# Kernel optimization log

Measured on AMD Instinct MI355X. Metric: run time of the kernel, lower is better.

Reference implementation:

```python
"""Hybrid decoder trunk: two Hymba-style parallel-head-group layers.

Each layer: pre-RMSNorm -> ONE combined input projection whose columns are
partitioned between (A) a sliding-window grouped-query attention head group
(window 128, QK-norm, T5 relative-position bias shared across layers, learned
per-head attention sinks, banded 128-query blocks) and (B) a Mamba-2 SSD head
group (depthwise causal conv on x/B/C, grouped B/C, chunked scan, gated
RMSNorm with SiLU(z)). Head-group outputs are concatenated and mapped by ONE
output projection into the residual stream. Then pre-RMSNorm -> dense
squared-ReLU MLP (4 * D_MODEL) -> residual.

Inputs: x (BATCH, SEQ, D_MODEL) float32 plus per-layer parameters stacked on a
leading DEPTH axis and one shared relative-position bias table (32, 8).
Output: (BATCH, SEQ, D_MODEL).
"""
import math
import jax, jax.numpy as jnp
from jax import lax

D_MODEL = 1024
BATCH = 8
SEQ = 2048
DEPTH = 2

HEAD_DIM = 64
N_Q_HEADS = 8
N_KV_HEADS = 2
WINDOW = 128
BLOCK = 128
N_BUCKETS = 32
MAX_DISTANCE = 128
SSM_HEADS = 8
SSM_HEAD_DIM = 64
SSM_GROUPS = 2
SSM_STATE = 128
CONV_WIDTH = 4
CHUNK = 128
D_FF = 4 * D_MODEL

D_ATTN = N_Q_HEADS * HEAD_DIM
D_KV = N_KV_HEADS * HEAD_DIM
D_SSM = SSM_HEADS * SSM_HEAD_DIM
D_BC = SSM_GROUPS * SSM_STATE
D_CONV = D_SSM + 2 * D_BC
D_MIX = D_ATTN + D_SSM
D_IN = D_ATTN + 2 * D_KV + D_SSM + D_CONV + SSM_HEADS
SPLITS = [D_ATTN, D_ATTN + D_KV, D_ATTN + 2 * D_KV, D_ATTN + 2 * D_KV + D_SSM,
          D_ATTN + 2 * D_KV + D_SSM + D_CONV]
EPS = 1e-6


def rms_norm(x, g):
    xf = x.astype(jnp.float32)
    y = xf * lax.rsqrt(jnp.mean(jnp.square(xf), axis=-1, keepdims=True) + EPS)
    return (y * g.astype(jnp.float32)).astype(x.dtype)


def t5_causal_bucket(dist):
    max_exact = N_BUCKETS // 2
    d_f = jnp.maximum(dist, 1).astype(jnp.float32)
    large = max_exact + (jnp.log(d_f / max_exact) / math.log(MAX_DISTANCE / max_exact)
                         * (N_BUCKETS - max_exact)).astype(jnp.int32)
    large = jnp.minimum(large, N_BUCKETS - 1)
    return jnp.where(dist < max_exact, dist, large)


def band_bias_and_mask(rel_bias, n_blocks):
    qi = jnp.arange(BLOCK)[:, None]
    kj = jnp.arange(2 * BLOCK)[None, :]
    dist = qi + BLOCK - kj
    in_window = (dist >= 0) & (dist < WINDOW)
    bucket = t5_causal_bucket(jnp.clip(dist, 0, None))
    bias = jnp.transpose(rel_bias[bucket], (2, 0, 1))
    key_pos = jnp.arange(n_blocks)[:, None] * BLOCK + kj - BLOCK
    mask = in_window[None] & (key_pos >= 0)[:, None, :]
    return bias, mask


def sliding_window_attention(q, k, v, q_gain, k_gain, sinks, bias, mask):
    b, s = q.shape[:2]
    nb = s // BLOCK
    g = N_Q_HEADS // N_KV_HEADS
    q = rms_norm(q.reshape(b, s, N_Q_HEADS, HEAD_DIM), q_gain)
    k = rms_norm(k.reshape(b, s, N_KV_HEADS, HEAD_DIM), k_gain)
    v = v.reshape(b, s, N_KV_HEADS, HEAD_DIM)
    qb = q.reshape(b, nb, BLOCK, N_KV_HEADS, g, HEAD_DIM)

    def band(t):
        t = t.reshape(b, nb, BLOCK, N_KV_HEADS, HEAD_DIM)
        prev = jnp.pad(t, ((0, 0), (1, 0), (0, 0), (0, 0), (0, 0)))[:, :-1]
        return jnp.concatenate([prev, t], axis=2)

    kb, vb = band(k), band(v)
    scores = jnp.einsum('bnqhgd,bnkhd->bnhgqk', qb, kb).astype(jnp.float32) * (HEAD_DIM ** -0.5)
    scores = scores + bias.reshape(N_KV_HEADS, g, BLOCK, 2 * BLOCK).astype(jnp.float32)
    scores = jnp.where(mask[None, :, None, None], scores, -jnp.inf)
    sink = jnp.broadcast_to(sinks.reshape(N_KV_HEADS, g, 1, 1).astype(jnp.float32),
                            scores.shape[:-1] + (1,))
    probs = jax.nn.softmax(jnp.concatenate([scores, sink], axis=-1), axis=-1)[..., :-1]
    out = jnp.einsum('bnhgqk,bnkhd->bnqhgd', probs.astype(v.dtype), vb)
    return out.reshape(b, s, D_ATTN)


def causal_depthwise_conv(u, w, bias):
    out = lax.conv_general_dilated(u, w[:, None, :], window_strides=(1,),
                                   padding=[(CONV_WIDTH - 1, 0)],
                                   dimension_numbers=('NWC', 'WIO', 'NWC'),
                                   feature_group_count=u.shape[-1])
    return out + bias


def ssd_mixer(z, xbc, dt_raw, conv_w, conv_b, dt_bias, a_log, d_skip, norm_g):
    f32 = jnp.float32
    b, s = z.shape[:2]
    nc = s // CHUNK
    r = SSM_HEADS // SSM_GROUPS
    xbc = jax.nn.silu(causal_depthwise_conv(xbc, conv_w, conv_b))
    xs, bm, cm = jnp.split(xbc, [D_SSM, D_SSM + D_BC], axis=-1)
    xs = xs.astype(f32).reshape(b, nc, CHUNK, SSM_GROUPS, r, SSM_HEAD_DIM)
    bm = bm.astype(f32).reshape(b, nc, CHUNK, SSM_GROUPS, SSM_STATE)
    cm = cm.astype(f32).reshape(b, nc, CHUNK, SSM_GROUPS, SSM_STATE)
    dt = jax.nn.softplus(dt_raw.astype(f32) + dt_bias.astype(f32)).reshape(b, nc, CHUNK, SSM_GROUPS, r)
    a = -jnp.exp(a_log.astype(f32)).reshape(SSM_GROUPS, r)
    a_cs = jnp.cumsum(dt * a, axis=2)
    xdt = xs * dt[..., None]
    li = jnp.arange(CHUNK)
    causal = (li[:, None] >= li[None, :])[:, :, None, None]
    seg = a_cs[:, :, :, None] - a_cs[:, :, None, :]
    decay = jnp.exp(jnp.where(causal, seg, -jnp.inf))
    cb = jnp.einsum('bclgn,bcsgn->bclsg', cm, bm)
    y_diag = jnp.einsum('bclsgr,bcsgrp->bclgrp', cb[..., None] * decay, xdt)
    decay_to_end = jnp.exp(a_cs[:, :, -1:] - a_cs)
    states = jnp.einsum('bclgn,bclgr,bclgrp->bcgrpn', bm, decay_to_end, xdt)
    chunk_decay = jnp.exp(a_cs[:, :, -1])

    def step(h, inp):
        st, dec = inp
        return h * dec[..., None, None] + st, h

    h0 = jnp.zeros((b, SSM_GROUPS, r, SSM_HEAD_DIM, SSM_STATE), f32)
    _, prev = lax.scan(step, h0, (jnp.moveaxis(states, 1, 0), jnp.moveaxis(chunk_decay, 1, 0)))
    prev = jnp.moveaxis(prev, 0, 1)
    y_off = jnp.einsum('bclgn,bcgrpn,bclgr->bclgrp', cm, prev, jnp.exp(a_cs))
    y = y_diag + y_off + xs * d_skip.astype(f32).reshape(SSM_GROUPS, r)[:, :, None]
    y = y.reshape(b, s, D_SSM) * jax.nn.silu(z.astype(f32))
    yg = y.reshape(b, s, SSM_GROUPS, D_SSM // SSM_GROUPS)
    yg = yg * lax.rsqrt(jnp.mean(jnp.square(yg), axis=-1, keepdims=True) + EPS)
    y = yg.reshape(b, s, D_SSM) * norm_g.astype(f32)
    return y.astype(z.dtype)


def setup_inputs(seed: int = 0) -> dict:
    key = jax.random.key(seed)
    ks = jax.random.split(key, 20)
    nrm = jax.random.normal
    dt0 = jnp.exp(jax.random.uniform(ks[9], (DEPTH, SSM_HEADS), minval=math.log(1e-3), maxval=math.log(1e-1)))
    return {
        "x": nrm(ks[0], (BATCH, SEQ, D_MODEL), jnp.float32),
        "mix_norm_g": 1.0 + 0.01 * nrm(ks[1], (DEPTH, D_MODEL), jnp.float32),
        "w_in": nrm(ks[2], (DEPTH, D_MODEL, D_IN), jnp.float32) * D_MODEL ** -0.5,
        "q_gain": 1.0 + 0.01 * nrm(ks[3], (DEPTH, HEAD_DIM), jnp.float32),
        "k_gain": 1.0 + 0.01 * nrm(ks[4], (DEPTH, HEAD_DIM), jnp.float32),
        "sinks": 0.5 * nrm(ks[5], (DEPTH, N_Q_HEADS), jnp.float32),
        "rel_bias": 0.1 * nrm(ks[6], (N_BUCKETS, N_Q_HEADS), jnp.float32),
        "conv_w": nrm(ks[7], (DEPTH, CONV_WIDTH, D_CONV), jnp.float32) * CONV_WIDTH ** -0.5,
        "conv_b": 0.01 * nrm(ks[8], (DEPTH, D_CONV), jnp.float32),
        "dt_bias": dt0 + jnp.log(-jnp.expm1(-dt0)),
        "a_log": jnp.log(jax.random.uniform(ks[10], (DEPTH, SSM_HEADS), minval=1.0, maxval=16.0)),
        "d_skip": 1.0 + 0.01 * nrm(ks[11], (DEPTH, SSM_HEADS), jnp.float32),
        "ssm_norm_g": 1.0 + 0.01 * nrm(ks[12], (DEPTH, D_SSM), jnp.float32),
        "w_out": nrm(ks[13], (DEPTH, D_MIX, D_MODEL), jnp.float32) * D_MIX ** -0.5,
        "mlp_norm_g": 1.0 + 0.01 * nrm(ks[14], (DEPTH, D_MODEL), jnp.float32),
        "w_up": nrm(ks[15], (DEPTH, D_MODEL, D_FF), jnp.float32) * D_MODEL ** -0.5,
        "w_down": nrm(ks[16], (DEPTH, D_FF, D_MODEL), jnp.float32) * D_FF ** -0.5,
    }


def reference(x, mix_norm_g, w_in, q_gain, k_gain, sinks, rel_bias, conv_w, conv_b,
              dt_bias, a_log, d_skip, ssm_norm_g, w_out, mlp_norm_g, w_up, w_down):
    bias, mask = band_bias_and_mask(rel_bias, x.shape[1] // BLOCK)
    for l in range(DEPTH):
        h = rms_norm(x, mix_norm_g[l])
        proj = h @ w_in[l]
        q, k, v, z, xbc, dt_raw = jnp.split(proj, SPLITS, axis=-1)
        attn = sliding_window_attention(q, k, v, q_gain[l], k_gain[l], sinks[l], bias, mask)
        ssm = ssd_mixer(z, xbc, dt_raw, conv_w[l], conv_b[l], dt_bias[l], a_log[l],
                        d_skip[l], ssm_norm_g[l])
        x = x + jnp.concatenate([attn, ssm], axis=-1) @ w_out[l]
        h = rms_norm(x, mlp_norm_g[l])
        x = x + jnp.square(jax.nn.relu(h @ w_up[l])) @ w_down[l]
    return x
```

## Files before the change

kernel.hip:

```cpp
#include <hip/hip_runtime.h>
#include <cstdio>
#include <cstdint>
#define PROBE_REP 0


namespace pg8 {
#define PG8_LAS __attribute__((address_space(3)))
#define PG8_GAS __attribute__((address_space(1)))
typedef unsigned short bf16_t;
typedef short bf16x8 __attribute__((ext_vector_type(8)));
typedef float f32x4 __attribute__((ext_vector_type(4)));
typedef unsigned u32x4 __attribute__((ext_vector_type(4)));
constexpr int BM = 256, BK = 64, HALF = 128, HTB = HALF * BK * 2  , STAGE_BYTES = 8 * HTB, NXCD = 8, WGM = 8;

__host__ __device__ __forceinline__ int lds_byte(int r, int c) { const int st = (r >> 4) * 2 + (c >> 5), rr = r & 15, cc = c & 31, ob = rr * 64 + cc * 2; return st * 1024 + (ob ^ (((ob >> 9) & 1) << 5)); }
__host__ __device__ __forceinline__ void stage_rc(int b, int& R, int& C) { const int st = b / 1024, sb = b % 1024, swz = sb ^ (((sb >> 9) & 1) << 5); R = (st >> 1) * 16 + swz / 64; C = (st & 1) * 32 + (swz % 64) / 2; }
__host__ __device__ __forceinline__ int perm32(int rho) { const int n = rho >> 4, i = rho & 15; return 8 * (i >> 2) + 4 * n + (i & 3); }

struct Unit { int pm, pn; };
struct Gemm { const PG8_GAS bf16_t* A; const PG8_GAS bf16_t* Bt; int M, N, K, lda; };

struct StaticOrder {
    int nM, nN, nwg, G, c;
    __host__ __device__ void init(int M, int N, int G_, int c_) { nM = M / BM; nN = N / BM; nwg = nM * nN; G = G_; c = c_; }
// ... 223 lines not shown
#undef PG8_WAIT_V
#undef PG8_WAIT_L
#undef PG8_BAR
#undef PG8_SCHED
}
}

constexpr int NWAVES = 8, NTHREADS = NWAVES * 64;
constexpr int BATCH = 8, SEQ = 2048, D = 1024, M = BATCH * SEQ, FF = 4096, DEPTH = 2;
constexpr int D_IN = 2312, NPROJ = 2560, PP = pg8::PROJ_PITCH;
constexpr int CQ = 0, CZ = 512, CK = 1024, CV = 1152, CX = 1280, CBM = 1792, CCM = 2048;
constexpr float EPS = 1e-6f;
constexpr int GRID = 256, NGRP = 8, GRP = GRID / NGRP;

constexpr size_t MiB = 1u << 20;
constexpr size_t WS_CTL = 0, CTL_ZERO_BYTES = 1 * MiB;
constexpr size_t WS_SSQ = 1 * MiB;
constexpr size_t WS_DTRAW = 2 * MiB;
constexpr size_t WS_ACS = 2 * MiB + 512 * 1024, WS_CHDEC = 3 * MiB;
constexpr size_t WS_WIN = 4 * MiB, WS_WOUT = 14 * MiB, WS_WUP = 18 * MiB, WS_WDOWN = 34 * MiB;
constexpr size_t WS_XB = 50 * MiB;
constexpr size_t WS_BATCH0 = 82 * MiB, BATCH_STRIDE = 20 * MiB;
constexpr size_t BO_PROJ = 0;
constexpr size_t BO_STATES = 9 * MiB;
constexpr size_t BO_PREV = 13 * MiB;
constexpr size_t BO_YPART = 15 * MiB;
constexpr size_t BO_CC = 19 * MiB;
constexpr size_t BO_HID = 0;
constexpr size_t WS_END = WS_BATCH0 + BATCH * BATCH_STRIDE;
static_assert(WS_END <= 256 * MiB, "d_ws map");
constexpr int CW_BAR = 4096, CW_GRP = 16384, GRP_BAR_STRIDE = 4096;

constexpr int RING_OFF = 0, RING_BYTES = 131072;
constexpr int LDSCTL_OFF = RING_BYTES, MISC_OFF = LDSCTL_OFF + 320, RSTD_OFF = LDSCTL_OFF + 512, PTR_OFF = RSTD_OFF + 4096;
constexpr int LDS_BYTES = 147456;
static_assert(PTR_OFF + 512 <= LDS_BYTES, "LDS map");

#define GAS __attribute__((address_space(1)))
#define LAS __attribute__((address_space(3)))
typedef unsigned short bf16;
typedef unsigned v4u __attribute__((ext_vector_type(4)));
typedef unsigned v2u __attribute__((ext_vector_type(2)));
typedef float f32x4 __attribute__((ext_vector_type(4)));
#define LDS_WAIT() asm volatile("s_waitcnt lgkmcnt(0)" ::: "memory")
#define VM_WAIT() asm volatile("s_waitcnt vmcnt(0)" ::: "memory")
__device__ __forceinline__ unsigned f2bf(float f) { unsigned u = __builtin_bit_cast(unsigned, f); return (u + 0x7fffu + ((u >> 16) & 1u)) >> 16; }
__device__ __forceinline__ unsigned pk2(float lo, float hi) { return f2bf(lo) | (f2bf(hi) << 16); }
__device__ __forceinline__ float bflo(unsigned w) { return __uint_as_float(w << 16); }
__device__ __forceinline__ float bfhi(unsigned w) { return __uint_as_float(w & 0xffff0000u); }
__device__ __forceinline__ float silu_f(float v) { return v / (1.f + expf(-v)); }
__device__ __forceinline__ float softplus_f(float v) { return fmaxf(v, 0.f) + log1pf(expf(-fabsf(v))); }

#define XB_TMO      128
#define XB_XCNT(j)  (256  + 64 * (j))
#define XB_XSUB(j)  (1280 + 64 * (j))
#define XB_XGEN(j)  (2304 + 64 * (j))
#define XB_TOP      3328
#define XB_TOPGEN   3392
#define XCD_BAR_WORDS 3456
#define XB_SPIN_CAP (1u << 22)
__device__ __forceinline__ unsigned xb_ld(unsigned* p)              { return __hip_atomic_load(p, __ATOMIC_RELAXED, __HIP_MEMORY_SCOPE_AGENT); }
__device__ __forceinline__ unsigned xb_add(unsigned* p, unsigned v) { return __hip_atomic_fetch_add(p, v, __ATOMIC_RELAXED, __HIP_MEMORY_SCOPE_AGENT); }
__device__ __forceinline__ unsigned xb_xcc_id() { return (unsigned)__builtin_amdgcn_s_getreg((3 << 11) | 20) & 0xFu; }
#define XB_SPIN(cond, bar) do { unsigned _sp = 0; while (cond) { __builtin_amdgcn_s_sleep(1); \
    if ((++_sp & 255u) == 0u) { if (xb_ld(&(bar)[XB_TMO])) break; if (_sp > XB_SPIN_CAP) { atomicAdd(&(bar)[XB_TMO], 1u); break; } } } } while (0)
struct XcdBarrier { unsigned* bar; unsigned x; unsigned total; volatile LAS unsigned* st; };
__device__ __forceinline__ XcdBarrier xcd_barrier_post(unsigned* bar, volatile LAS unsigned* st, unsigned total) {
    XcdBarrier b; b.bar = bar; b.x = xb_xcc_id(); b.total = total; b.st = st;
    if (threadIdx.x == 0) (void)xb_add(&bar[XB_XCNT(b.x)], 1u);
// ... 147 lines not shown
        const f32x4 a = p[0], b = p[1];
        float s = (a.x + a.y) + (a.z + a.w) + (b.x + b.y) + (b.z + b.w);
        s += shx(s, 1, F.lane);
        if (h == 0) tab[i * 256 + r] = 1.0f / sqrtf(s * (1.0f / D) + EPS);
    }
    LDS_WAIT(); __syncthreads();
}
__device__ __forceinline__ int t5_bucket(int d) {
    if (d < 16) return d;
    return 16 + (d >= 19) + (d >= 21) + (d >= 24) + (d >= 27) + (d >= 31) + (d >= 35) + (d >= 40) + (d >= 46) + (d >= 52) + (d >= 59) + (d >= 67) + (d >= 77) + (d >= 87) + (d >= 99) + (d >= 113);
}
__device__ __forceinline__ void ld8(const GAS bf16* p, float (&v)[8]) {
    const v4u w = *(const GAS v4u*)p;
    v[0] = bflo(w.x); v[1] = bfhi(w.x); v[2] = bflo(w.y); v[3] = bfhi(w.y); v[4] = bflo(w.z); v[5] = bfhi(w.z); v[6] = bflo(w.w); v[7] = bfhi(w.w);
}
typedef short bf16x8_t __attribute__((ext_vector_type(8)));
typedef float f32x16 __attribute__((ext_vector_type(16)));
constexpr float LOG2E = 1.4426950408889634f;
__device__ __forceinline__ unsigned pkbf(float lo, float hi) { return pg8::cvt_pk_bf16(lo, hi); }
__device__ __forceinline__ int crow32(int i, int hh) { return (i & 3) + 8 * (i >> 2) + 4 * hh; }
__device__ __forceinline__ float silu_fast(float v) { return v * __builtin_amdgcn_rcpf(1.0f + __builtin_amdgcn_exp2f(-v * LOG2E)); }
__device__ __forceinline__ void unpk8(const v4u w, float (&v)[8]) {
    v[0] = bflo(w.x); v[1] = bfhi(w.x); v[2] = bflo(w.y); v[3] = bfhi(w.y); v[4] = bflo(w.z); v[5] = bfhi(w.z); v[6] = bflo(w.w); v[7] = bfhi(w.w);
}

typedef short v4i16_t __attribute__((ext_vector_type(4)));
template <int RH, int RSEC> __device__ __forceinline__ bf16x8_t tr_frag(const LAS unsigned char* img, int stride, int rbase, int cbase, int lane) {
    const LAS unsigned char* p = img + (rbase + RH * (lane >> 5) + ((lane & 15) >> 2)) * stride + (cbase + 16 * ((lane >> 4) & 1) + 4 * (lane & 3)) * 2;
    const v4i16_t a = __builtin_amdgcn_ds_read_tr16_b64_v4i16((LAS v4i16_t*)p), b = __builtin_amdgcn_ds_read_tr16_b64_v4i16((LAS v4i16_t*)(p + RSEC * stride));
    return (bf16x8_t){a[0], a[1], a[2], a[3], b[0], b[1], b[2], b[3]};
}
constexpr int AT_KS = 0, AT_KSTRIDE = 144, AT_VT = 36864, AT_VSTRIDE = 192, AT_BIAS = AT_VT + 256 * AT_VSTRIDE;
constexpr int AT_BN = 192, AT_END = AT_BIAS + 4 * AT_BN * 4;
static_assert(AT_END <= RING_BYTES, "attention LDS");
__device__ __forceinline__ void attn_fast(Frame& F, int L, bool dummy = false) {
    GAS bf16* PROJ = (GAS bf16*)FB(BO_PROJ);
    const GAS float* qg = FIN(I_QG) + L * 64; const GAS float* kg = FIN(I_KG) + L * 64; const GAS float* sinks = FIN(I_SINK) + L * 8; const GAS float* rel_bias = FIN(I_RELB);
    LAS unsigned char* Ks = F.lds + AT_KS; LAS unsigned char* Vt = F.lds + AT_VT; LAS float* biasR = (LAS float*)(F.lds + AT_BIAS);
    const int tid = F.tid, lane = F.lane, wave = F.wave, q = lane & 31, hh = lane >> 5;
    const int unit = F.li, kvh = unit >> 4, qb = unit & 15, m0 = qb * 128;
    const int gi = wave >> 1, qh = wave & 1, hq = kvh * 4 + gi;
    v4u qraw[2][4];
#pragma unroll
    for (int s = 0; s < 2; ++s)
#pragma unroll
        for (int d0 = 0; d0 < 4; ++d0) qraw[s][d0] = *(const GAS v4u*)(PROJ + (size_t)(m0 + 64 * qh + 32 * s + q) * PP + CQ + hq * 64 + d0 * 16 + hh * 8);
    v4u kwv[4], vwv[4];
#pragma unroll
    for (int i = 0; i < 4; ++i) { const int c = tid + NTHREADS * i, key = c >> 3, part = c & 7; const bool valid = (qb > 0) || (key >= 128); const unsigned msk = valid ? 0xffffffffu : 0u;
        const GAS bf16* kp = PROJ + (size_t)(valid ? m0 + key - 128 : 0) * PP + CK + kvh * 64 + part * 8;
        v4u a_ = *(const GAS v4u*)kp, b_ = *(const GAS v4u*)(kp + (CV - CK));
        a_.x &= msk; a_.y &= msk; a_.z &= msk; a_.w &= msk; b_.x &= msk; b_.y &= msk; b_.z &= msk; b_.w &= msk; kwv[i] = a_; vwv[i] = b_; }
    const f32x4 kg0 = *(const GAS f32x4*)(kg + (tid & 7) * 8), kg1 = *(const GAS f32x4*)(kg + (tid & 7) * 8 + 4);
    f32x4 qgv[4][2];
#pragma unroll
    for (int d0 = 0; d0 < 4; ++d0) { qgv[d0][0] = *(const GAS f32x4*)(qg + d0 * 16 + hh * 8); qgv[d0][1] = *(const GAS f32x4*)(qg + d0 * 16 + hh * 8 + 4); }
    const float sinkv = sinks[hq];
    float bent[2];
#pragma unroll
    for (int k = 0; k < 2; ++k) { const int x = tid + NTHREADS * k, g_ = x / AT_BN, xx = x - g_ * AT_BN; const bool ok = (x < 4 * AT_BN) && (xx >= 32) && (xx < 160);
        const float v = rel_bias[t5_bucket(ok ? 159 - xx : 0) * 8 + kvh * 4 + (ok ? g_ : 0)]; bent[k] = ok ? v * LOG2E : 0.f; }
    __syncthreads();
    biasR[tid] = bent[0]; if (tid + NTHREADS < 4 * AT_BN) biasR[tid + NTHREADS] = bent[1];
#pragma unroll
    for (int i = 0; i < 4; ++i) {
        const int c = tid + NTHREADS * i, key = c >> 3, part = c & 7;
        const v4u kw = kwv[i], vw = vwv[i];
// ... 93 lines not shown
}
__device__ __forceinline__ void convw_load(ConvW8& W, const GAS float* cw, const GAS float* cb) {
#pragma unroll
    for (int k = 0; k < 4; ++k) { W.w[k][0] = *(const GAS f32x4*)(cw + k * 1024); W.w[k][1] = *(const GAS f32x4*)(cw + k * 1024 + 4); }
    W.b[0] = *(const GAS f32x4*)cb; W.b[1] = *(const GAS f32x4*)(cb + 4);
}
__device__ __forceinline__ void convw_load(ConvW4& W, const GAS float* cw, const GAS float* cb) {
#pragma unroll
    for (int k = 0; k < 4; ++k) W.w[k] = *(const GAS f32x4*)(cw + k * 1024);
    W.b = *(const GAS f32x4*)cb;
}
template <int NR> __device__ __forceinline__ void conv_row(const Raw8<NR>& R, const ConvW8& W, int r, float (&out)[8]) {
    float acc[8];
#pragma unroll
    for (int e = 0; e < 8; ++e) acc[e] = W.b[e >> 2][e & 3];
#pragma unroll
    for (int k = 0; k < 4; ++k) { float u[8]; unpk8(R.u[r + k], u);
#pragma unroll
        for (int e = 0; e < 8; ++e) acc[e] += W.w[k][e >> 2][e & 3] * u[e]; }
#pragma unroll
    for (int e = 0; e < 8; ++e) out[e] = silu_fast(acc[e]);
}
template <int NR> __device__ __forceinline__ void conv_row(const Raw4<NR>& R, const ConvW4& W, int r, float (&out)[4]) {
    float acc[4];
#pragma unroll
    for (int e = 0; e < 4; ++e) acc[e] = W.b[e];
#pragma unroll
    for (int k = 0; k < 4; ++k) { const v2u x = R.u[r + k]; const float u[4] = {bflo(x.x), bfhi(x.x), bflo(x.y), bfhi(x.y)};
#pragma unroll
        for (int e = 0; e < 4; ++e) acc[e] += W.w[k][e] * u[e]; }
#pragma unroll
    for (int e = 0; e < 4; ++e) out[e] = silu_fast(acc[e]);
}
constexpr int S1_BSTR = 320, S1_XSTR = 576, S1_BMT = 0, S1_XW = 128 * S1_BSTR, S1_DT = S1_XW + 128 * S1_XSTR, S1_ACS = S1_DT + 2048, S1_WT = S1_ACS + 2048, S1_END = S1_WT + 64;
static_assert(S1_END <= RING_BYTES, "SSD part 1 LDS");
__device__ __forceinline__ void ssd_states(Frame& F, int L) {
    const GAS bf16* PROJ = (const GAS bf16*)FB(BO_PROJ);
    const GAS float* conv_w = FIN(I_CONVW) + (size_t)L * 4 * 1024; const GAS float* conv_b = FIN(I_CONVB) + L * 1024;
    const GAS float* dt_bias = FIN(I_DTB) + L * 8; const GAS float* a_log = FIN(I_ALOG) + L * 8;
    const GAS float* DTRAW = (const GAS float*)FWS(WS_DTRAW) + (size_t)F.b * SEQ * 8; GAS float* ACS = (GAS float*)FWS(WS_ACS) + (size_t)F.b * SEQ * 8;
    GAS float* DTV = (GAS float*)FWS(WS_DTV) + (size_t)F.b * SEQ * 8; GAS float* CHDEC = (GAS float*)FWS(WS_CHDEC) + F.b * 128;
    GAS float* STATES = (GAS float*)FB(BO_STATES);
    LAS unsigned char* BmT = F.lds + S1_BMT; LAS unsigned char* XW = F.lds + S1_XW;
    LAS float* dt_l = (LAS float*)(F.lds + S1_DT); LAS float* acs_l = (LAS float*)(F.lds + S1_ACS); LAS float* wt = (LAS float*)(F.lds + S1_WT);
    const int wave = F.wave, unit = F.li, c = unit >> 1, g = unit & 1, m0 = c * 128;
    int tid = F.tid; asm volatile("" : "+v"(tid));
    int lane = tid & 63, q = lane & 31, hh = lane >> 5;
    const int xcg = tid & 31, xl0 = (tid >> 5) * 8, xcol = CX + g * 256 + xcg * 8;
    const int bcg = tid & 15, bl0 = (tid >> 4) * 4, bcol = CBM + g * 128 + bcg * 8;
    Raw8<8> xr; ConvW8 xw; Raw8<4> br; ConvW8 bw;
    conv_load(xr, PROJ, m0, c, xl0, xcol); convw_load(xw, conv_w + (xcol - CX), conv_b + (xcol - CX));
    conv_load(br, PROJ, m0, c, bl0, bcol); convw_load(bw, conv_w + (bcol - CX), conv_b + (bcol - CX));
    const int ar = tid >> 7, al = tid & 127, ahead = 4 * g + ar;
    const float dtraw = DTRAW[(size_t)(m0 + al) * 8 + ahead], dtb = dt_bias[ahead], alog = a_log[ahead];
    __syncthreads();
    { const float dtv = softplus_f(dtraw + dtb);
      float v = dtv * (-expf(alog));
#pragma unroll
      for (int o = 1; o < 64; o <<= 1) { const float t = shup(v, o, lane); if (lane >= o) v += t; }
      if (lane == 63) wt[wave] = v;
      LDS_WAIT(); __syncthreads();
      if (wave & 1) v += wt[wave - 1];
      dt_l[tid] = dtv; acs_l[tid] = v; ACS[(size_t)(m0 + al) * 8 + ahead] = v; DTV[(size_t)(m0 + al) * 8 + ahead] = dtv;
      if (al == 127) CHDEC[c * 8 + ahead] = expf(v); }
#pragma unroll
    for (int r = 0; r < 4; ++r) { float o[8]; conv_row(br, bw, r, o);
        v4u pk; pk.x = pkbf(o[0], o[1]); pk.y = pkbf(o[2], o[3]); pk.z = pkbf(o[4], o[5]); pk.w = pkbf(o[6], o[7]);
        *(LAS v4u*)(BmT + (bl0 + r) * S1_BSTR + bcg * 16) = pk; }
    LDS_WAIT(); __syncthreads();
    { const int r4 = xcg >> 3; const float aend = acs_l[r4 * 128 + 127];
#pragma unroll
      for (int r = 0; r < 8; ++r) { float o[8]; conv_row(xr, xw, r, o); const int l = xl0 + r;
          const float sc = dt_l[r4 * 128 + l] * __builtin_amdgcn_exp2f((aend - acs_l[r4 * 128 + l]) * LOG2E);
          v4u pk; pk.x = pkbf(o[0] * sc, o[1] * sc); pk.y = pkbf(o[2] * sc, o[3] * sc); pk.z = pkbf(o[4] * sc, o[5] * sc); pk.w = pkbf(o[6] * sc, o[7] * sc);
          *(LAS v4u*)(XW + l * S1_XSTR + xcg * 16) = pk; } }
    LDS_WAIT(); __syncthreads();
    asm volatile("" : "+v"(tid)); lane = tid & 63; q = lane & 31; hh = lane >> 5;
    { const int r4 = wave >> 1, nt0 = (wave & 1) * 2, head = 4 * g + r4;
      f32x16 St[2][2] = {{{}, {}}, {{}, {}}};
#pragma unroll
      for (int ks = 0; ks < 8; ++ks) { bf16x8_t af[2], bfr[2];
#pragma unroll
          for (int pt = 0; pt < 2; ++pt) af[pt] = tr_frag<8, 4>(XW, S1_XSTR, 16 * ks, r4 * 64 + 32 * pt, lane);
#pragma unroll
          for (int nn = 0; nn < 2; ++nn) bfr[nn] = tr_frag<8, 4>(BmT, S1_BSTR, 16 * ks, 32 * (nt0 + nn), lane);
#pragma unroll
          for (int pt = 0; pt < 2; ++pt)
#pragma unroll
              for (int nn = 0; nn < 2; ++nn) St[pt][nn] = __builtin_amdgcn_mfma_f32_32x32x16_bf16(af[pt], bfr[nn], St[pt][nn], 0, 0, 0); }
      GAS float* sp = STATES + ((size_t)c * 8 + head) * 8192 + 32 * nt0 + q;
#pragma unroll
      for (int pt = 0; pt < 2; ++pt)
#pragma unroll
          for (int nn = 0; nn < 2; ++nn)
#pragma unroll
              for (int e = 0; e < 16; ++e) sp[(32 * pt + crow32(e, hh)) * 128 + 32 * nn] = St[pt][nn][e]; }
}
__device__ __forceinline__ void ssd_scan(Frame& F, int L) {
    const GAS float* STATES = (const GAS float*)FB(BO_STATES); const GAS float* CHDEC = (const GAS float*)FWS(WS_CHDEC) + F.b * 128; GAS bf16* PREV = (GAS bf16*)FB(BO_PREV);
    for (int idx = F.li * NTHREADS + F.tid; idx < 8 * 64 * 32; idx += GRP * NTHREADS) {
        const int n4 = idx & 31, p = (idx >> 5) & 63, head = idx >> 11;
        f32x4 s[16]; float dec[16];
#pragma unroll
        for (int c = 0; c < 16; ++c) { const size_t o = ((size_t)c * 8 + head) * 8192 + p * 128 + 4 * n4; s[c] = *(const GAS f32x4*)(STATES + o); dec[c] = CHDEC[c * 8 + head]; }
        f32x4 h = {0.f, 0.f, 0.f, 0.f};
#pragma unroll
        for (int c = 0; c < 16; ++c) { const size_t o = ((size_t)c * 8 + head) * 8192 + p * 128 + 4 * n4;
            v2u w; w.x = pkbf(h.x, h.y); w.y = pkbf(h.z, h.w); *(GAS v2u*)(PREV + o) = w;
            h = h * dec[c] + s[c]; }
    }
}
constexpr int S3_XSTR = 320, S3_CM = 0, S3_BM = 34816, S3_XD = 0, S3_PV = 128 * S3_XSTR, S3_PVH = 64 * SD_ROW, S3_Z = S3_PV + 2 * S3_PVH;
constexpr int S3_DT = S3_Z + 128 * SD_ROW, S3_ACS = S3_DT + 2048, S3_RSS = S3_ACS + 2048, S3_NG = S3_RSS + 2048, S3_END = S3_NG + 1024;
static_assert(S3_BM + 34816 <= S3_DT && S3_END <= RING_BYTES && 128 * 528 <= S3_DT, "SSD part 3 LDS");
__device__ __forceinline__ void ssd_out(Frame& F, int L, bool dummy = false) {
    GAS bf16* PROJ = (GAS bf16*)FB(BO_PROJ); const GAS bf16* PREV = (const GAS bf16*)FB(BO_PREV);
    const GAS float* conv_w = FIN(I_CONVW) + (size_t)L * 4 * 1024; const GAS float* conv_b = FIN(I_CONVB) + L * 1024;
    const GAS float* d_skip = FIN(I_DSKIP) + L * 8; const GAS float* ssm_g = FIN(I_SSMG) + L * 512;
    const GAS float* ACS = (const GAS float*)FWS(WS_ACS) + (size_t)F.b * SEQ * 8; const GAS float* DTV = (const GAS float*)FWS(WS_DTV) + (size_t)F.b * SEQ * 8;
    LAS unsigned char* Cm = F.lds + S3_CM; LAS unsigned char* Bm = F.lds + S3_BM; LAS unsigned char* Zt = F.lds + S3_Z;
    LAS float* dt_l = (LAS float*)(F.lds + S3_DT); LAS float* acs_l = (LAS float*)(F.lds + S3_ACS); LAS float* rss = (LAS float*)(F.lds + S3_RSS);
    const int wave = F.wave, unit = F.li, c = unit >> 1, g = unit & 1, m0 = c * 128;
    int tid = F.tid; asm volatile("" : "+v"(tid));
    int lane = tid & 63, q = lane & 31, hh = lane >> 5;
    const int bcg = tid & 31, bl0 = (tid >> 5) * 8, isC = bcg >> 4, bn0 = (bcg & 15) * 8, bcol = (isC ? CCM : CBM) + g * 128 + bn0;
    Raw8<8> br; ConvW8 bw;
    conv_load(br, PROJ, m0, c, bl0, bcol); convw_load(bw, conv_w + (bcol - CX), conv_b + (bcol - CX));
    const float dt_in = DTV[(size_t)(m0 + (tid & 127)) * 8 + 4 * g + (tid >> 7)], acs_in = ACS[(size_t)(m0 + (tid & 127)) * 8 + 4 * g + (tid >> 7)];
    const float ng_in = ssm_g[g * 256 + (tid & 255)];
    LAS float* ng_l = (LAS float*)(F.lds + S3_NG);
    __syncthreads();
    dt_l[tid] = dt_in; acs_l[tid] = acs_in * LOG2E;
    if (tid < 256) ng_l[tid] = ng_in;
#pragma unroll
    for (int r = 0; r < 8; ++r) { float o[8]; conv_row(br, bw, r, o);
        v4u pk; pk.x = pkbf(o[0], o[1]); pk.y = pkbf(o[2], o[3]); pk.z = pkbf(o[4], o[5]); pk.w = pkbf(o[6], o[7]);
        *(LAS v4u*)((isC ? Cm : Bm) + (bl0 + r) * SD_ROW + bn0 * 2) = pk; }
    v4u pw[4], zw[4]; Raw4<8> xr; ConvW4 xw;
    const int xcg = tid & 31, xl0 = (tid >> 5) * 8, xh = xcg >> 4, xp0 = (xcg & 15) * 4;
#define S3_D1_LOAD_PZ(hp_) do { \
        _Pragma("unroll") for (int k = 0; k < 4; ++k) { const int ch = tid + NTHREADS * k; \
            { const int hd = ch >> 10, rem = ch & 1023, p = rem >> 4, n8 = rem & 15; pw[k] = *(const GAS v4u*)(PREV + ((size_t)c * 8 + 4 * g + 2 * (hp_) + hd) * 8192 + p * 128 + n8 * 8); } \
            { const int l = ch >> 4, c8 = ch & 15; zw[k] = *(const GAS v4u*)(PROJ + (size_t)(m0 + l) * PP + CZ + (4 * g + 2 * (hp_)) * 64 + c8 * 8); } } } while (0)
#define S3_D1_LOAD_X(hp_) do { \
        const int col0 = CX + (4 * g + 2 * (hp_) + xh) * 64 + xp0; conv_load(xr, PROJ, m0, c, xl0, col0); convw_load(xw, conv_w + (col0 - CX), conv_b + (col0 - CX)); } while (0)
    S3_D1_LOAD_PZ(0); S3_D1_LOAD_X(0);
    LDS_WAIT(); __syncthreads();
    asm volatile("" : "+v"(tid)); lane = tid & 63; q = lane & 31; hh = lane >> 5;
    const int j = (wave < 4) ? (wave & 3) : 3 - (wave & 3), h2 = wave >> 2;
    f32x16 cbT[4]; bf16x8_t cf[8];
#pragma unroll
    for (int ks = 0; ks < 8; ++ks) cf[ks] = *(const LAS bf16x8_t*)(Cm + (32 * j + q) * SD_ROW + (16 * ks + 8 * hh) * 2);
#pragma unroll
    for (int i = 0; i < 4; ++i) { f32x16 acc = {};
        if (i <= j) {
#pragma unroll
            for (int ks = 0; ks < 8; ++ks) { const bf16x8_t bfr = *(const LAS bf16x8_t*)(Bm + (32 * i + q) * SD_ROW + (16 * ks + 8 * hh) * 2);
                acc = __builtin_amdgcn_mfma_f32_32x32x16_bf16(bfr, cf[ks], acc, 0, 0, 0); } }
        cbT[i] = acc; }
    unsigned vk[2][16];
#pragma unroll
    for (int hp = 0; hp < 2; ++hp) {
        if (hp == 1) S3_D1_LOAD_X(1);
        __syncthreads();
        {
          const int r = 2 * hp + xh;
#pragma unroll
          for (int rr = 0; rr < 8; ++rr) { float o[4]; conv_row(xr, xw, rr, o); const int l = xl0 + rr; const float dtv = dt_l[r * 128 + l];
              v2u pk; pk.x = pkbf(o[0] * dtv, o[1] * dtv); pk.y = pkbf(o[2] * dtv, o[3] * dtv);
              *(LAS v2u*)(F.lds + S3_XD + l * S3_XSTR + (xh * 64 + xp0) * 2) = pk; }
#pragma unroll
          for (int k = 0; k < 4; ++k) { const int ch = tid + NTHREADS * k;
              { const int hd = ch >> 10, rem = ch & 1023, p = rem >> 4, n8 = rem & 15; *(LAS v4u*)(F.lds + S3_PV + hd * S3_PVH + p * SD_ROW + n8 * 16) = pw[k]; }
              { const int l = ch >> 4, c8 = ch & 15; *(LAS v4u*)(Zt + l * SD_ROW + c8 * 16) = zw[k]; } } }
        LDS_WAIT(); __syncthreads();
        asm volatile("" : "+v"(tid)); lane = tid & 63; q = lane & 31; hh = lane >> 5;
        const int r = 2 * hp + h2, head = 4 * g + r;
        const LAS unsigned char* XD = F.lds + S3_XD; const LAS unsigned char* P1 = F.lds + S3_PV + h2 * S3_PVH;
        f32x16 O[2] = {{}, {}};
#pragma unroll
        for (int ks = 0; ks < 8; ++ks)
#pragma unroll
            for (int pt = 0; pt < 2; ++pt) { const bf16x8_t af = *(const LAS bf16x8_t*)(P1 + (32 * pt + q) * SD_ROW + (16 * ks + 8 * hh) * 2);
                O[pt] = __builtin_amdgcn_mfma_f32_32x32x16_bf16(af, cf[ks], O[pt], 0, 0, 0); }
        const float acl = acs_l[r * 128 + 32 * j + q], diag = d_skip[head] * __builtin_amdgcn_rcpf(dt_l[r * 128 + 32 * j + q]);
        { const float ea = __builtin_amdgcn_exp2f(acl);
#pragma unroll
          for (int pt = 0; pt < 2; ++pt)
#pragma unroll
              for (int e = 0; e < 16; ++e) O[pt][e] *= ea; }
        const int qm = q - 4 * hh;
#pragma unroll
        for (int i = 0; i < 4; ++i) { if (i <= j) {
            float xv[16];
            const LAS float* ap = acs_l + r * 128 + 32 * i + 4 * hh;
            float av[16];
#pragma unroll
            for (int e = 0; e < 16; ++e) av[e] = ap[(e & 3) + 8 * (e >> 2)];
            if (i < j) {
#pragma unroll
                for (int e = 0; e < 16; ++e) xv[e] = cbT[i][e] * __builtin_amdgcn_exp2f(acl - av[e]);
            } else {
#pragma unroll
                for (int e = 0; e < 16; ++e) { const int t0 = (e & 3) + 8 * (e >> 2);
                    const float m01 = (t0 <= qm) ? 1.0f : 0.0f, dg = (t0 == qm) ? diag : 0.0f;
                    xv[e] = cbT[i][e] * __builtin_amdgcn_exp2f(fminf(acl - av[e], 0.f)) * m01 + dg; } }
#pragma unroll
            for (int s2 = 0; s2 < 2; ++s2) { v4u w; w.x = pkbf(xv[8 * s2 + 0], xv[8 * s2 + 1]); w.y = pkbf(xv[8 * s2 + 2], xv[8 * s2 + 3]); w.z = pkbf(xv[8 * s2 + 4], xv[8 * s2 + 5]); w.w = pkbf(xv[8 * s2 + 6], xv[8 * s2 + 7]);
                const bf16x8_t xf = __builtin_bit_cast(bf16x8_t, w);
#pragma unroll
                for (int pt = 0; pt < 2; ++pt)
                    O[pt] = __builtin_amdgcn_mfma_f32_32x32x16_bf16(tr_frag<4, 8>(XD, S3_XSTR, 32 * i + 16 * s2, 64 * h2 + 32 * pt, lane), xf, O[pt], 0, 0, 0); } } }
        if (hp == 0) S3_D1_LOAD_PZ(1);
        float ss = 0.f;
#pragma unroll
        for (int pt = 0; pt < 2; ++pt)
#pragma unroll
            for (int g4 = 0; g4 < 4; ++g4) { const int p = 32 * pt + 8 * g4 + 4 * hh;
                const v2u zz = *(const LAS v2u*)(Zt + (32 * j + q) * SD_ROW + (64 * h2 + p) * 2);
                const float u0 = O[pt][4 * g4] * silu_fast(bflo(zz.x)), u1 = O[pt][4 * g4 + 1] * silu_fast(bfhi(zz.x)), u2 = O[pt][4 * g4 + 2] * silu_fast(bflo(zz.y)), u3 = O[pt][4 * g4 + 3] * silu_fast(bfhi(zz.y));
                ss += (u0 * u0 + u1 * u1) + (u2 * u2 + u3 * u3);
                vk[hp][pt * 8 + g4 * 2] = pkbf(u0, u1); vk[hp][pt * 8 + g4 * 2 + 1] = pkbf(u2, u3); }
        ss += shx(ss, 32, lane);
        if (hh == 0) rss[r * 128 + 32 * j + q] = ss;
    }
#undef S3_D1_LOAD_PZ
#undef S3_D1_LOAD_X
    LDS_WAIT(); __syncthreads();
    asm volatile("" : "+v"(tid)); lane = tid & 63; q = lane & 31; hh = lane >> 5;
    { const int l = 32 * j + q; const float tot = (rss[l] + rss[128 + l]) + (rss[256 + l] + rss[384 + l]);
      const float rn = __builtin_amdgcn_rsqf(tot * (1.0f / 256.0f) + EPS);
      LAS unsigned char* Ot = F.lds;
#pragma unroll
      for (int hp = 0; hp < 2; ++hp) { const int r = 2 * hp + h2, head = 4 * g + r;
#pragma unroll
          for (int pt = 0; pt < 2; ++pt)
#pragma unroll
              for (int g4 = 0; g4 < 4; ++g4) { const int p = 32 * pt + 8 * g4 + 4 * hh;
                  const f32x4 ng = *(const LAS f32x4*)(ng_l + r * 64 + p);
                  const unsigned w0 = vk[hp][pt * 8 + g4 * 2], w1 = vk[hp][pt * 8 + g4 * 2 + 1];
                  v2u w; w.x = pkbf(bflo(w0) * rn * ng.x, bfhi(w0) * rn * ng.y); w.y = pkbf(bflo(w1) * rn * ng.z, bfhi(w1) * rn * ng.w);
                  *(LAS v2u*)(Ot + l * 528 + (r * 64 + p) * 2) = w; } } }
    LDS_WAIT(); __syncthreads();
    asm volatile("" : "+v"(tid));
#pragma unroll
    for (int k = 0; k < 8; ++k) { const int ch = tid + NTHREADS * k, l = ch >> 5, c8 = ch & 31;
        const v4u w = *(const LAS v4u*)(F.lds + l * 528 + c8 * 16);
        GAS bf16* orow = dummy ? (GAS bf16*)FB(BO_STATES) + (size_t)(m0 + l) * 512 : PROJ + (size_t)(m0 + l) * PP + CZ;
        *(GAS v4u*)(orow + g * 256 + c8 * 8) = w; }
}

__device__ __forceinline__ void ph_inproj(Frame& F, int L) {
    LAS float* rstd_tab = (LAS float*)(F.lds + RSTD_OFF);
    int li_ = F.li; asm volatile("" : "+s"(li_)); pg8::GroupOrder S; S.init(NPROJ, li_);
    const GAS f32x4* sp = (const GAS f32x4*)((const GAS float*)FWS(WS_SSQ) + ((size_t)F.b * SEQ + (li_ & 7) * 256 + (F.tid >> 1)) * 16 + (F.tid & 1) * 8);
    pg8::Gemm g{(const GAS bf16*)FWS(WS_XB) + (size_t)F.b * SEQ * D, (const GAS bf16*)FWS(WS_WIN) + (size_t)L * NPROJ * D, SEQ, NPROJ, D, D};
    pg8::EpiProj E{(GAS bf16*)FB(BO_PROJ), (GAS float*)FWS(WS_DTRAW) + (size_t)F.b * SEQ * 8, rstd_tab, sp[0], sp[1]};
    pg8::gemm_phase<pg8::EpiProj, pg8::GroupOrder, true, true>(F.lds + RING_OFF, g, S, E);
}
__device__ __forceinline__ void ph_outproj(Frame& F, int L, bool dummy = false) {
    int li_ = F.li; asm volatile("" : "+s"(li_)); pg8::GroupOrder S; S.init(D, li_);
    pg8::Gemm g{(const GAS bf16*)FB(BO_PROJ), (const GAS bf16*)FWS(WS_WOUT) + (size_t)L * D * D, SEQ, D, D, PP};
    GAS bf16* XBb = (GAS bf16*)FWS(WS_XB) + (size_t)F.b * SEQ * D;
    pg8::EpiRes<false> E{XBb, (GAS float*)FWS(WS_SSQ) + (size_t)F.b * SEQ * 16, nullptr, dummy ? (GAS bf16*)FB(BO_YPART) : XBb};
    pg8::gemm_phase<pg8::EpiRes<false>, pg8::GroupOrder, false, true>(F.lds + RING_OFF, g, S, E);
}
__device__ __forceinline__ void ph_up(Frame& F, int L) {
// ... 84 lines not shown
```

Before: 857.2 us.

## Keep SSD chunk conv outputs in LDS across state and output phases

Enlarges the mixer LDS region so the conv'd dt-scaled X and B tiles computed in the state phase stay resident for the output phase. The output phase no longer recomputes the X/B convolutions or reloads the ACS/DTV arrays from global memory, and those global writes are dropped. The decay weight is now applied to the B fragments at MFMA time instead of being folded into X. The cost is higher LDS use per workgroup, which may reduce occupancy, plus extra bf16 scaling work in the state loop.

Measured after the change: 848.0 us. About the same (-1.1%).

```diff
diff --git a/kernel.hip b/kernel.hip
--- a/kernel.hip
+++ b/kernel.hip
@@ -279,9 +279,10 @@
 constexpr int CW_BAR = 4096, CW_GRP = 16384, GRP_BAR_STRIDE = 4096;
 
 constexpr int RING_OFF = 0, RING_BYTES = 131072;
-constexpr int LDSCTL_OFF = RING_BYTES, MISC_OFF = LDSCTL_OFF + 320, RSTD_OFF = LDSCTL_OFF + 512, PTR_OFF = RSTD_OFF + 4096;
-constexpr int LDS_BYTES = 147456;
-static_assert(PTR_OFF + 512 <= LDS_BYTES, "LDS map");
+constexpr int MIX_BYTES = 155648;
+constexpr int LDSCTL_OFF = MIX_BYTES, MISC_OFF = LDSCTL_OFF + 320, RSTD_OFF = LDSCTL_OFF + 512, PTR_OFF = RSTD_OFF + 4096;
+constexpr int LDS_BYTES = 163840;
+static_assert(PTR_OFF + 512 <= LDS_BYTES && RING_BYTES <= MIX_BYTES, "LDS map");
 
 #define GAS __attribute__((address_space(1)))
 #define LAS __attribute__((address_space(3)))
@@ -495,7 +496,7 @@
 }
 constexpr int AT_KS = 0, AT_KSTRIDE = 144, AT_VT = 36864, AT_VSTRIDE = 192, AT_BIAS = AT_VT + 256 * AT_VSTRIDE;
 constexpr int AT_BN = 192, AT_END = AT_BIAS + 4 * AT_BN * 4;
-static_assert(AT_END <= RING_BYTES, "attention LDS");
+static_assert(AT_END <= MIX_BYTES, "attention LDS");
 __device__ __forceinline__ void attn_fast(Frame& F, int L, bool dummy = false) {
     GAS bf16* PROJ = (GAS bf16*)FB(BO_PROJ);
     const GAS float* qg = FIN(I_QG) + L * 64; const GAS float* kg = FIN(I_KG) + L * 64; const GAS float* sinks = FIN(I_SINK) + L * 8; const GAS float* rel_bias = FIN(I_RELB);
@@ -655,17 +656,22 @@
 #pragma unroll
     for (int e = 0; e < 4; ++e) out[e] = silu_fast(acc[e]);
 }
-constexpr int S1_BSTR = 320, S1_XSTR = 576, S1_BMT = 0, S1_XW = 128 * S1_BSTR, S1_DT = S1_XW + 128 * S1_XSTR, S1_ACS = S1_DT + 2048, S1_WT = S1_ACS + 2048, S1_END = S1_WT + 64;
-static_assert(S1_END <= RING_BYTES, "SSD part 1 LDS");
+constexpr int P_XSTR = 576, P_BSTR = 304, P_XD = 0, P_BM = P_XD + 128 * P_XSTR, P_CM = P_BM + 128 * P_BSTR, P_FREE = P_CM + 128 * SD_ROW, P_DT = MIX_BYTES - 4096, P_ACS = P_DT + 2048;
+static_assert(P_FREE + 4096 <= P_DT, "SSD LDS map");
+__device__ __forceinline__ bf16x8_t scale_frag(bf16x8_t f, const f32x4 s0, const f32x4 s1) {
+    const v4u w = __builtin_bit_cast(v4u, f); v4u o;
+    o.x = pkbf(bflo(w.x) * s0.x, bfhi(w.x) * s0.y); o.y = pkbf(bflo(w.y) * s0.z, bfhi(w.y) * s0.w); o.z = pkbf(bflo(w.z) * s1.x, bfhi(w.z) * s1.y); o.w = pkbf(bflo(w.w) * s1.z, bfhi(w.w) * s1.w);
+    return __builtin_bit_cast(bf16x8_t, o);
+}
+constexpr int S1_W = P_CM, S1_WT = S1_W + 2048;
 __device__ __forceinline__ void ssd_states(Frame& F, int L) {
     const GAS bf16* PROJ = (const GAS bf16*)FB(BO_PROJ);
     const GAS float* conv_w = FIN(I_CONVW) + (size_t)L * 4 * 1024; const GAS float* conv_b = FIN(I_CONVB) + L * 1024;
     const GAS float* dt_bias = FIN(I_DTB) + L * 8; const GAS float* a_log = FIN(I_ALOG) + L * 8;
-    const GAS float* DTRAW = (const GAS float*)FWS(WS_DTRAW) + (size_t)F.b * SEQ * 8; GAS float* ACS = (GAS float*)FWS(WS_ACS) + (size_t)F.b * SEQ * 8;
-    GAS float* DTV = (GAS float*)FWS(WS_DTV) + (size_t)F.b * SEQ * 8; GAS float* CHDEC = (GAS float*)FWS(WS_CHDEC) + F.b * 128;
+    const GAS float* DTRAW = (const GAS float*)FWS(WS_DTRAW) + (size_t)F.b * SEQ * 8; GAS float* CHDEC = (GAS float*)FWS(WS_CHDEC) + F.b * 128;
     GAS float* STATES = (GAS float*)FB(BO_STATES);
-    LAS unsigned char* BmT = F.lds + S1_BMT; LAS unsigned char* XW = F.lds + S1_XW;
-    LAS float* dt_l = (LAS float*)(F.lds + S1_DT); LAS float* acs_l = (LAS float*)(F.lds + S1_ACS); LAS float* wt = (LAS float*)(F.lds + S1_WT);
+    LAS unsigned char* XD = F.lds + P_XD; LAS unsigned char* BM = F.lds + P_BM;
+    LAS float* dt_l = (LAS float*)(F.lds + P_DT); LAS float* acs_l = (LAS float*)(F.lds + P_ACS); LAS float* w_l = (LAS float*)(F.lds + S1_W); LAS float* wt = (LAS float*)(F.lds + S1_WT);
     const int wave = F.wave, unit = F.li, c = unit >> 1, g = unit & 1, m0 = c * 128;
     int tid = F.tid; asm volatile("" : "+v"(tid));
     int lane = tid & 63, q = lane & 31, hh = lane >> 5;
@@ -677,6 +683,7 @@
     const int ar = tid >> 7, al = tid & 127, ahead = 4 * g + ar;
     const float dtraw = DTRAW[(size_t)(m0 + al) * 8 + ahead], dtb = dt_bias[ahead], alog = a_log[ahead];
     __syncthreads();
+    float acs_v;
     { const float dtv = softplus_f(dtraw + dtb);
       float v = dtv * (-expf(alog));
 #pragma unroll
@@ -684,29 +691,30 @@
       if (lane == 63) wt[wave] = v;
       LDS_WAIT(); __syncthreads();
       if (wave & 1) v += wt[wave - 1];
-      dt_l[tid] = dtv; acs_l[tid] = v; ACS[(size_t)(m0 + al) * 8 + ahead] = v; DTV[(size_t)(m0 + al) * 8 + ahead] = dtv;
+      dt_l[tid] = dtv; acs_l[tid] = v * LOG2E; acs_v = v * LOG2E;
       if (al == 127) CHDEC[c * 8 + ahead] = expf(v); }
 #pragma unroll
     for (int r = 0; r < 4; ++r) { float o[8]; conv_row(br, bw, r, o);
         v4u pk; pk.x = pkbf(o[0], o[1]); pk.y = pkbf(o[2], o[3]); pk.z = pkbf(o[4], o[5]); pk.w = pkbf(o[6], o[7]);
-        *(LAS v4u*)(BmT + (bl0 + r) * S1_BSTR + bcg * 16) = pk; }
+        *(LAS v4u*)(BM + (bl0 + r) * P_BSTR + bcg * 16) = pk; }
     LDS_WAIT(); __syncthreads();
-    { const int r4 = xcg >> 3; const float aend = acs_l[r4 * 128 + 127];
-#pragma unroll
-      for (int r = 0; r < 8; ++r) { float o[8]; conv_row(xr, xw, r, o); const int l = xl0 + r;
-          const float sc = dt_l[r4 * 128 + l] * __builtin_amdgcn_exp2f((aend - acs_l[r4 * 128 + l]) * LOG2E);
+    w_l[tid] = __builtin_amdgcn_exp2f(acs_l[ar * 128 + 127] - acs_v);
+    { const int r4 = xcg >> 3;
+#pragma unroll
+      for (int r = 0; r < 8; ++r) { float o[8]; conv_row(xr, xw, r, o); const int l = xl0 + r; const float sc = dt_l[r4 * 128 + l];
           v4u pk; pk.x = pkbf(o[0] * sc, o[1] * sc); pk.y = pkbf(o[2] * sc, o[3] * sc); pk.z = pkbf(o[4] * sc, o[5] * sc); pk.w = pkbf(o[6] * sc, o[7] * sc);
-          *(LAS v4u*)(XW + l * S1_XSTR + xcg * 16) = pk; } }
+          *(LAS v4u*)(XD + l * P_XSTR + xcg * 16) = pk; } }
     LDS_WAIT(); __syncthreads();
     asm volatile("" : "+v"(tid)); lane = tid & 63; q = lane & 31; hh = lane >> 5;
     { const int r4 = wave >> 1, nt0 = (wave & 1) * 2, head = 4 * g + r4;
       f32x16 St[2][2] = {{{}, {}}, {{}, {}}};
 #pragma unroll
       for (int ks = 0; ks < 8; ++ks) { bf16x8_t af[2], bfr[2];
-#pragma unroll
-          for (int pt = 0; pt < 2; ++pt) af[pt] = tr_frag<8, 4>(XW, S1_XSTR, 16 * ks, r4 * 64 + 32 * pt, lane);
-#pragma unroll
-          for (int nn = 0; nn < 2; ++nn) bfr[nn] = tr_frag<8, 4>(BmT, S1_BSTR, 16 * ks, 32 * (nt0 + nn), lane);
+          const f32x4 w0 = *(const LAS f32x4*)(w_l + r4 * 128 + 16 * ks + 8 * hh), w1 = *(const LAS f32x4*)(w_l + r4 * 128 + 16 * ks + 8 * hh + 4);
+#pragma unroll
+          for (int pt = 0; pt < 2; ++pt) af[pt] = tr_frag<8, 4>(XD, P_XSTR, 16 * ks, r4 * 64 + 32 * pt, lane);
+#pragma unroll
+          for (int nn = 0; nn < 2; ++nn) bfr[nn] = scale_frag(tr_frag<8, 4>(BM, P_BSTR, 16 * ks, 32 * (nt0 + nn), lane), w0, w1);
 #pragma unroll
           for (int pt = 0; pt < 2; ++pt)
 #pragma unroll
@@ -733,41 +741,32 @@
             h = h * dec[c] + s[c]; }
     }
 }
-constexpr int S3_XSTR = 320, S3_CM = 0, S3_BM = 34816, S3_XD = 0, S3_PV = 128 * S3_XSTR, S3_PVH = 64 * SD_ROW, S3_Z = S3_PV + 2 * S3_PVH;
-constexpr int S3_DT = S3_Z + 128 * SD_ROW, S3_ACS = S3_DT + 2048, S3_RSS = S3_ACS + 2048, S3_NG = S3_RSS + 2048, S3_END = S3_NG + 1024;
-static_assert(S3_BM + 34816 <= S3_DT && S3_END <= RING_BYTES && 128 * 528 <= S3_DT, "SSD part 3 LDS");
+constexpr int S3_PV = P_BM, S3_PVH = 64 * SD_ROW, S3_Z = S3_PV + 2 * S3_PVH, S3_NG = P_FREE, S3_RSS = S3_NG + 1024;
+static_assert(S3_Z + 128 * SD_ROW <= P_FREE && S3_RSS + 2048 <= P_DT && 128 * 528 <= P_DT, "SSD part 3 LDS");
 __device__ __forceinline__ void ssd_out(Frame& F, int L, bool dummy = false) {
     GAS bf16* PROJ = (GAS bf16*)FB(BO_PROJ); const GAS bf16* PREV = (const GAS bf16*)FB(BO_PREV);
     const GAS float* conv_w = FIN(I_CONVW) + (size_t)L * 4 * 1024; const GAS float* conv_b = FIN(I_CONVB) + L * 1024;
     const GAS float* d_skip = FIN(I_DSKIP) + L * 8; const GAS float* ssm_g = FIN(I_SSMG) + L * 512;
-    const GAS float* ACS = (const GAS float*)FWS(WS_ACS) + (size_t)F.b * SEQ * 8; const GAS float* DTV = (const GAS float*)FWS(WS_DTV) + (size_t)F.b * SEQ * 8;
-    LAS unsigned char* Cm = F.lds + S3_CM; LAS unsigned char* Bm = F.lds + S3_BM; LAS unsigned char* Zt = F.lds + S3_Z;
-    LAS float* dt_l = (LAS float*)(F.lds + S3_DT); LAS float* acs_l = (LAS float*)(F.lds + S3_ACS); LAS float* rss = (LAS float*)(F.lds + S3_RSS);
+    LAS unsigned char* Cm = F.lds + P_CM; LAS unsigned char* Bm = F.lds + P_BM; LAS unsigned char* Zt = F.lds + S3_Z; const LAS unsigned char* XD = F.lds + P_XD;
+    LAS float* dt_l = (LAS float*)(F.lds + P_DT); LAS float* acs_l = (LAS float*)(F.lds + P_ACS); LAS float* rss = (LAS float*)(F.lds + S3_RSS); LAS float* ng_l = (LAS float*)(F.lds + S3_NG);
     const int wave = F.wave, unit = F.li, c = unit >> 1, g = unit & 1, m0 = c * 128;
     int tid = F.tid; asm volatile("" : "+v"(tid));
     int lane = tid & 63, q = lane & 31, hh = lane >> 5;
-    const int bcg = tid & 31, bl0 = (tid >> 5) * 8, isC = bcg >> 4, bn0 = (bcg & 15) * 8, bcol = (isC ? CCM : CBM) + g * 128 + bn0;
-    Raw8<8> br; ConvW8 bw;
-    conv_load(br, PROJ, m0, c, bl0, bcol); convw_load(bw, conv_w + (bcol - CX), conv_b + (bcol - CX));
-    const float dt_in = DTV[(size_t)(m0 + (tid & 127)) * 8 + 4 * g + (tid >> 7)], acs_in = ACS[(size_t)(m0 + (tid & 127)) * 8 + 4 * g + (tid >> 7)];
+    const int ccg = tid & 15, cl0 = (tid >> 4) * 4, ccol = CCM + g * 128 + ccg * 8;
+    Raw8<4> cr; ConvW8 cw;
+    conv_load(cr, PROJ, m0, c, cl0, ccol); convw_load(cw, conv_w + (ccol - CX), conv_b + (ccol - CX));
     const float ng_in = ssm_g[g * 256 + (tid & 255)];
-    LAS float* ng_l = (LAS float*)(F.lds + S3_NG);
-    __syncthreads();
-    dt_l[tid] = dt_in; acs_l[tid] = acs_in * LOG2E;
-    if (tid < 256) ng_l[tid] = ng_in;
-#pragma unroll
-    for (int r = 0; r < 8; ++r) { float o[8]; conv_row(br, bw, r, o);
-        v4u pk; pk.x = pkbf(o[0], o[1]); pk.y = pkbf(o[2], o[3]); pk.z = pkbf(o[4], o[5]); pk.w = pkbf(o[6], o[7]);
-        *(LAS v4u*)((isC ? Cm : Bm) + (bl0 + r) * SD_ROW + bn0 * 2) = pk; }
-    v4u pw[4], zw[4]; Raw4<8> xr; ConvW4 xw;
-    const int xcg = tid & 31, xl0 = (tid >> 5) * 8, xh = xcg >> 4, xp0 = (xcg & 15) * 4;
+    v4u pw[4], zw[4];
 #define S3_D1_LOAD_PZ(hp_) do { \
         _Pragma("unroll") for (int k = 0; k < 4; ++k) { const int ch = tid + NTHREADS * k; \
             { const int hd = ch >> 10, rem = ch & 1023, p = rem >> 4, n8 = rem & 15; pw[k] = *(const GAS v4u*)(PREV + ((size_t)c * 8 + 4 * g + 2 * (hp_) + hd) * 8192 + p * 128 + n8 * 8); } \
             { const int l = ch >> 4, c8 = ch & 15; zw[k] = *(const GAS v4u*)(PROJ + (size_t)(m0 + l) * PP + CZ + (4 * g + 2 * (hp_)) * 64 + c8 * 8); } } } while (0)
-#define S3_D1_LOAD_X(hp_) do { \
-        const int col0 = CX + (4 * g + 2 * (hp_) + xh) * 64 + xp0; conv_load(xr, PROJ, m0, c, xl0, col0); convw_load(xw, conv_w + (col0 - CX), conv_b + (col0 - CX)); } while (0)
-    S3_D1_LOAD_PZ(0); S3_D1_LOAD_X(0);
+    S3_D1_LOAD_PZ(0);
+#pragma unroll
+    for (int r = 0; r < 4; ++r) { float o[8]; conv_row(cr, cw, r, o);
+        v4u pk; pk.x = pkbf(o[0], o[1]); pk.y = pkbf(o[2], o[3]); pk.z = pkbf(o[4], o[5]); pk.w = pkbf(o[6], o[7]);
+        *(LAS v4u*)(Cm + (cl0 + r) * SD_ROW + ccg * 16) = pk; }
+    if (tid < 256) ng_l[tid] = ng_in;
     LDS_WAIT(); __syncthreads();
     asm volatile("" : "+v"(tid)); lane = tid & 63; q = lane & 31; hh = lane >> 5;
     const int j = (wave < 4) ? (wave & 3) : 3 - (wave & 3), h2 = wave >> 2;
@@ -778,20 +777,14 @@
     for (int i = 0; i < 4; ++i) { f32x16 acc = {};
         if (i <= j) {
 #pragma unroll
-            for (int ks = 0; ks < 8; ++ks) { const bf16x8_t bfr = *(const LAS bf16x8_t*)(Bm + (32 * i + q) * SD_ROW + (16 * ks + 8 * hh) * 2);
+            for (int ks = 0; ks < 8; ++ks) { const bf16x8_t bfr = *(const LAS bf16x8_t*)(Bm + (32 * i + q) * P_BSTR + (16 * ks + 8 * hh) * 2);
                 acc = __builtin_amdgcn_mfma_f32_32x32x16_bf16(bfr, cf[ks], acc, 0, 0, 0); } }
         cbT[i] = acc; }
     unsigned vk[2][16];
 #pragma unroll
     for (int hp = 0; hp < 2; ++hp) {
-        if (hp == 1) S3_D1_LOAD_X(1);
         __syncthreads();
         {
-          const int r = 2 * hp + xh;
-#pragma unroll
-          for (int rr = 0; rr < 8; ++rr) { float o[4]; conv_row(xr, xw, rr, o); const int l = xl0 + rr; const float dtv = dt_l[r * 128 + l];
-              v2u pk; pk.x = pkbf(o[0] * dtv, o[1] * dtv); pk.y = pkbf(o[2] * dtv, o[3] * dtv);
-              *(LAS v2u*)(F.lds + S3_XD + l * S3_XSTR + (xh * 64 + xp0) * 2) = pk; }
 #pragma unroll
           for (int k = 0; k < 4; ++k) { const int ch = tid + NTHREADS * k;
               { const int hd = ch >> 10, rem = ch & 1023, p = rem >> 4, n8 = rem & 15; *(LAS v4u*)(F.lds + S3_PV + hd * S3_PVH + p * SD_ROW + n8 * 16) = pw[k]; }
@@ -799,7 +792,7 @@
         LDS_WAIT(); __syncthreads();
         asm volatile("" : "+v"(tid)); lane = tid & 63; q = lane & 31; hh = lane >> 5;
         const int r = 2 * hp + h2, head = 4 * g + r;
-        const LAS unsigned char* XD = F.lds + S3_XD; const LAS unsigned char* P1 = F.lds + S3_PV + h2 * S3_PVH;
+        const LAS unsigned char* P1 = F.lds + S3_PV + h2 * S3_PVH;
         f32x16 O[2] = {{}, {}};
 #pragma unroll
         for (int ks = 0; ks < 8; ++ks)
@@ -833,7 +826,7 @@
                 const bf16x8_t xf = __builtin_bit_cast(bf16x8_t, w);
 #pragma unroll
                 for (int pt = 0; pt < 2; ++pt)
-                    O[pt] = __builtin_amdgcn_mfma_f32_32x32x16_bf16(tr_frag<4, 8>(XD, S3_XSTR, 32 * i + 16 * s2, 64 * h2 + 32 * pt, lane), xf, O[pt], 0, 0, 0); } } }
+                    O[pt] = __builtin_amdgcn_mfma_f32_32x32x16_bf16(tr_frag<4, 8>(XD, P_XSTR, 32 * i + 16 * s2, 64 * r + 32 * pt, lane), xf, O[pt], 0, 0, 0); } } }
         if (hp == 0) S3_D1_LOAD_PZ(1);
         float ss = 0.f;
 #pragma unroll
@@ -848,14 +841,13 @@
         if (hh == 0) rss[r * 128 + 32 * j + q] = ss;
     }
 #undef S3_D1_LOAD_PZ
-#undef S3_D1_LOAD_X
     LDS_WAIT(); __syncthreads();
     asm volatile("" : "+v"(tid)); lane = tid & 63; q = lane & 31; hh = lane >> 5;
     { const int l = 32 * j + q; const float tot = (rss[l] + rss[128 + l]) + (rss[256 + l] + rss[384 + l]);
       const float rn = __builtin_amdgcn_rsqf(tot * (1.0f / 256.0f) + EPS);
       LAS unsigned char* Ot = F.lds;
 #pragma unroll
-      for (int hp = 0; hp < 2; ++hp) { const int r = 2 * hp + h2, head = 4 * g + r;
+      for (int hp = 0; hp < 2; ++hp) { const int r = 2 * hp + h2;
 #pragma unroll
           for (int pt = 0; pt < 2; ++pt)
 #pragma unroll
```
